# Kernel tuning notes

Measured on AMD Instinct MI355X. Metric: run time of the kernel, lower is better.

The kernel has to match this reference:

```python
"""Hybrid decoder block: parallel Mamba-2 SSD and S5 head groups sharing one input and one output projection, followed by a squared-ReLU MLP, with 16 Hymba-style meta tokens prepended.

Inputs: x (BATCH, SEQ, D_MODEL) float32, meta_tokens (N_META, D_MODEL), per-layer parameters stacked on a leading DEPTH axis, final norm gain (D_MODEL,).
Output: (BATCH, SEQ, D_MODEL).
"""
import math
import jax, jax.numpy as jnp
from jax import lax

D_MODEL = 1024
BATCH = 2
SEQ = 8192
DEPTH = 1

N_META = 16
D_MIX = 2 * D_MODEL
D_SSD = D_MIX // 2
SSD_HEAD_DIM = 64
SSD_HEADS = D_SSD // SSD_HEAD_DIM
SSD_GROUPS = 2
SSD_HEADS_PER_GROUP = SSD_HEADS // SSD_GROUPS
SSD_STATE = 128
SSD_CONV = 4
SSD_CHUNK = 256
D_XBC = D_SSD + 2 * SSD_GROUPS * SSD_STATE
D_S5 = D_MIX - D_SSD
S5_GROUP_WIDTH = 16
S5_GROUPS = D_S5 // S5_GROUP_WIDTH
S5_STATE = 64
D_FF = 4 * D_MODEL
D_IN_PROJ = D_SSD + D_XBC + SSD_HEADS + D_S5
NORM_EPS = 1e-5
DT_MIN = 0.001
DT_MAX = 0.1


def _rmsnorm(x, g):
    xf = x.astype(jnp.float32)
    y = xf * lax.rsqrt(jnp.mean(xf * xf, axis=-1, keepdims=True) + NORM_EPS)
    return (y * g.astype(jnp.float32)).astype(x.dtype)


def _causal_depthwise_conv(x, w, b):
    k, c = w.shape
    y = lax.conv_general_dilated(x, w[:, None, :].astype(x.dtype), window_strides=(1,), padding=[(k - 1, 0)], dimension_numbers=('NWC', 'WIO', 'NWC'), feature_group_count=c)
    return y + b.astype(x.dtype)


def _ssd_mixer(xbc, dt_raw, z, dt_bias, a_log, d_skip, g_norm):
    bsz, length, _ = xbc.shape
    f32 = jnp.float32
    xbc = xbc.astype(f32)
    x_in = xbc[..., :D_SSD]
    b_in = xbc[..., D_SSD:D_SSD + SSD_GROUPS * SSD_STATE]
    c_in = xbc[..., D_SSD + SSD_GROUPS * SSD_STATE:]
    dt = jax.nn.softplus(dt_raw.astype(f32) + dt_bias.astype(f32))
    front = SSD_CHUNK - N_META
    n_real_chunks = -(-(length - N_META) // SSD_CHUNK)
    total = SSD_CHUNK * (1 + n_real_chunks)
    back = total - front - length
    pad = lambda t: jnp.pad(t, ((0, 0), (front, back), (0, 0)))
    n_chunks = total // SSD_CHUNK
    shp = (bsz, n_chunks, SSD_CHUNK, SSD_GROUPS)
    xc = pad(x_in).reshape(shp + (SSD_HEADS_PER_GROUP, SSD_HEAD_DIM))
    bc = pad(b_in).reshape(shp + (SSD_STATE,))
    cc = pad(c_in).reshape(shp + (SSD_STATE,))
    dtc = pad(dt).reshape(shp + (SSD_HEADS_PER_GROUP,))
    a = -jnp.exp(a_log.astype(f32)).reshape(SSD_GROUPS, SSD_HEADS_PER_GROUP)
    a_cs = jnp.cumsum(dtc * a, axis=2)
    xdt = xc * dtc[..., None]
    causal = jnp.tril(jnp.ones((SSD_CHUNK, SSD_CHUNK), dtype=bool))[:, :, None, None]
    seg = a_cs[:, :, :, None] - a_cs[:, :, None, :]
    decay = jnp.exp(jnp.where(causal, seg, -jnp.inf))
    cb = jnp.einsum('bclgn,bcsgn->bclsg', cc, bc)
    y_diag = jnp.einsum('bclsg,bclsgr,bcsgrp->bclgrp', cb, decay, xdt)
    decay_to_end = jnp.exp(a_cs[:, :, -1:] - a_cs)
    chunk_states = jnp.einsum('bclgn,bclgr,bclgrp->bcgrpn', bc, decay_to_end, xdt)
    chunk_decay = jnp.exp(a_cs[:, :, -1])

    def step(state, inp):
        dec, st = inp
        return state * dec[..., None, None] + st, state

    init = jnp.zeros((bsz, SSD_GROUPS, SSD_HEADS_PER_GROUP, SSD_HEAD_DIM, SSD_STATE), f32)
    _, prev = lax.scan(step, init, (jnp.moveaxis(chunk_decay, 1, 0), jnp.moveaxis(chunk_states, 1, 0)))
    prev = jnp.moveaxis(prev, 0, 1)
    y_off = jnp.einsum('bclgn,bcgrpn,bclgr->bclgrp', cc, prev, jnp.exp(a_cs))
    d = d_skip.astype(f32).reshape(SSD_GROUPS, SSD_HEADS_PER_GROUP, 1)
    y = (y_diag + y_off + xc * d).reshape(bsz, total, D_SSD)[:, front:front + length]
    y = y * jax.nn.silu(z.astype(f32))
    return _rmsnorm(y, g_norm)


def _s5_mixer(u, lam_re, lam_im, log_step, b_re, b_im, c_re, c_im, d_skip, w_glu, b_glu, g_norm):
    bsz, length, _ = u.shape
    f32 = jnp.float32
    u = u.astype(f32).reshape(bsz, length, S5_GROUPS, S5_GROUP_WIDTH)
    lr = lam_re.astype(f32)
    li = lam_im.astype(f32)
    step = jnp.exp(log_step.astype(f32))[:, None]
    mag = jnp.exp(lr * step)
    ab_re = mag * jnp.cos(li * step)
    ab_im = mag * jnp.sin(li * step)
    den = lr * lr + li * li
    coef_re = ((ab_re - 1.0) * lr + ab_im * li) / den
    coef_im = (ab_im * lr - (ab_re - 1.0) * li) / den
    br = b_re.astype(f32)
    bi = b_im.astype(f32)
    bb_re = coef_re[..., None] * br - coef_im[..., None] * bi
    bb_im = coef_re[..., None] * bi + coef_im[..., None] * br
    bu_re = jnp.einsum('blgh,gph->blgp', u, bb_re)
    bu_im = jnp.einsum('blgh,gph->blgp', u, bb_im)
    a_re = jnp.broadcast_to(ab_re, (1, length) + ab_re.shape)
    a_im = jnp.broadcast_to(ab_im, (1, length) + ab_im.shape)

    def combine(e_i, e_j):
        ar_i, ai_i, br_i, bi_i = e_i
        ar_j, ai_j, br_j, bi_j = e_j
        return (ar_j * ar_i - ai_j * ai_i,
                ar_j * ai_i + ai_j * ar_i,
                ar_j * br_i - ai_j * bi_i + br_j,
                ar_j * bi_i + ai_j * br_i + bi_j)

    _, _, s_re, s_im = lax.associative_scan(combine, (a_re, a_im, bu_re, bu_im), axis=1)
    y = (jnp.einsum('blgp,ghp->blgh', s_re, c_re.astype(f32))
         - jnp.einsum('blgp,ghp->blgh', s_im, c_im.astype(f32))
         + u * d_skip.astype(f32))
    y = jax.nn.gelu(y.reshape(bsz, length, D_S5), approximate=False)
    v = y @ w_glu.astype(f32) + b_glu.astype(f32)
    y = v[..., :D_S5] * jax.nn.sigmoid(v[..., D_S5:])
    return _rmsnorm(y, g_norm)


def setup_inputs(seed: int = 0) -> dict:
    key = jax.random.key(seed)
    ks = jax.random.split(key, 32)
    f32 = jnp.float32
    nrm = lambda k, s, sc: jax.random.normal(k, s, f32) * sc
    gain = lambda k, s: 1.0 + 0.01 * jax.random.normal(k, s, f32)
    dt = jnp.exp(jax.random.uniform(ks[6], (DEPTH, SSD_HEADS), f32) * (math.log(DT_MAX) - math.log(DT_MIN)) + math.log(DT_MIN))
    dt = jnp.maximum(dt, 1e-4)
    dt_bias = dt + jnp.log(-jnp.expm1(-dt))
    n_idx = jnp.arange(S5_STATE, dtype=f32)
    return {
        'x': nrm(ks[0], (BATCH, SEQ, D_MODEL), 1.0),
        'meta_tokens': nrm(ks[1], (N_META, D_MODEL), 1.0),
        'g_mix': gain(ks[2], (DEPTH, D_MODEL)),
        'w_in': nrm(ks[3], (DEPTH, D_MODEL, D_IN_PROJ), D_MODEL ** -0.5),
        'conv_w': nrm(ks[4], (DEPTH, SSD_CONV, D_XBC), SSD_CONV ** -0.5),
        'conv_b': nrm(ks[5], (DEPTH, D_XBC), 0.01),
        'dt_bias': dt_bias,
        'a_log': jnp.log(jax.random.uniform(ks[7], (DEPTH, SSD_HEADS), f32, 1.0, 16.0)),
        'd_ssd': gain(ks[8], (DEPTH, SSD_HEADS)),
        'g_ssd': gain(ks[9], (DEPTH, D_SSD)),
        'lam_re': -0.5 + nrm(ks[10], (DEPTH, S5_GROUPS, S5_STATE), 0.01),
        'lam_im': math.pi * n_idx + nrm(ks[11], (DEPTH, S5_GROUPS, S5_STATE), 0.01),
        'log_step': jax.random.uniform(ks[12], (DEPTH, S5_GROUPS), f32, math.log(DT_MIN), math.log(DT_MAX)),
        'b_re': nrm(ks[13], (DEPTH, S5_GROUPS, S5_STATE, S5_GROUP_WIDTH), (2 * S5_GROUP_WIDTH) ** -0.5),
        'b_im': nrm(ks[14], (DEPTH, S5_GROUPS, S5_STATE, S5_GROUP_WIDTH), (2 * S5_GROUP_WIDTH) ** -0.5),
        'c_re': nrm(ks[15], (DEPTH, S5_GROUPS, S5_GROUP_WIDTH, S5_STATE), S5_STATE ** -0.5),
        'c_im': nrm(ks[16], (DEPTH, S5_GROUPS, S5_GROUP_WIDTH, S5_STATE), S5_STATE ** -0.5),
        'd_s5': nrm(ks[17], (DEPTH, S5_GROUPS, S5_GROUP_WIDTH), 1.0),
        'w_glu': nrm(ks[18], (DEPTH, D_S5, 2 * D_S5), D_S5 ** -0.5),
        'b_glu': nrm(ks[19], (DEPTH, 2 * D_S5), 0.01),
        'g_s5': gain(ks[20], (DEPTH, D_S5)),
        'w_out': nrm(ks[21], (DEPTH, D_MIX, D_MODEL), D_MIX ** -0.5),
        'g_mlp': gain(ks[22], (DEPTH, D_MODEL)),
        'w_up': nrm(ks[23], (DEPTH, D_MODEL, D_FF), D_MODEL ** -0.5),
        'w_down': nrm(ks[24], (DEPTH, D_FF, D_MODEL), D_FF ** -0.5),
        'g_final': gain(ks[25], (D_MODEL,)),
    }


def reference(x, meta_tokens, g_mix, w_in, conv_w, conv_b, dt_bias, a_log, d_ssd, g_ssd, lam_re, lam_im, log_step, b_re, b_im, c_re, c_im, d_s5, w_glu, b_glu, g_s5, w_out, g_mlp, w_up, w_down, g_final):
    bsz = x.shape[0]
    meta = jnp.broadcast_to(meta_tokens.astype(x.dtype)[None], (bsz, N_META, D_MODEL))
    h = jnp.concatenate([meta, x], axis=1)
    o_xbc = D_SSD
    o_dt = D_SSD + D_XBC
    o_u = o_dt + SSD_HEADS
    for layer in range(DEPTH):
        n = _rmsnorm(h, g_mix[layer])
        proj = n @ w_in[layer]
        z = proj[..., :o_xbc]
        xbc = jax.nn.silu(_causal_depthwise_conv(proj[..., o_xbc:o_dt], conv_w[layer], conv_b[layer]))
        dt_raw = proj[..., o_dt:o_u]
        u = proj[..., o_u:]
        y_ssd = _ssd_mixer(xbc, dt_raw, z, dt_bias[layer], a_log[layer], d_ssd[layer], g_ssd[layer])
        y_s5 = _s5_mixer(u, lam_re[layer], lam_im[layer], log_step[layer], b_re[layer], b_im[layer], c_re[layer], c_im[layer], d_s5[layer], w_glu[layer], b_glu[layer], g_s5[layer])
        mix = jnp.concatenate([y_ssd.astype(h.dtype), y_s5.astype(h.dtype)], axis=-1)
        h = h + mix @ w_out[layer]
        m = _rmsnorm(h, g_mlp[layer]) @ w_up[layer]
        h = h + jnp.square(jax.nn.relu(m)) @ w_down[layer]
    return _rmsnorm(h, g_final)[:, N_META:].astype(x.dtype)
```

## Files before the change

### kernel.hip

```cpp
#include <hip/hip_runtime.h>
#include <cstdio>
#include <cstdint>
namespace pg8 {
#define PG8_LAS __attribute__((address_space(3)))
typedef unsigned short bf16_t;
typedef short bf16x8 __attribute__((ext_vector_type(8)));
typedef float f32x4 __attribute__((ext_vector_type(4)));
typedef unsigned u32x4 __attribute__((ext_vector_type(4)));
constexpr int BM = 256, BK = 64, HALF = 128, HTB = HALF * BK * 2  , STAGE_BYTES = 8 * HTB, NXCD = 8, WGM = 8;

__host__ __device__ __forceinline__ int lds_byte(int r, int c) { const int st = (r >> 4) * 2 + (c >> 5), rr = r & 15, cc = c & 31, ob = rr * 64 + cc * 2; return st * 1024 + (ob ^ (((ob >> 9) & 1) << 5)); }
__host__ __device__ __forceinline__ void stage_rc(int b, int& R, int& C) { const int st = b / 1024, sb = b % 1024, swz = sb ^ (((sb >> 9) & 1) << 5); R = (st >> 1) * 16 + swz / 64; C = (st & 1) * 32 + (swz % 64) / 2; }
__host__ __device__ __forceinline__ int perm32(int rho) { const int n = rho >> 4, i = rho & 15; return 8 * (i >> 2) + 4 * n + (i & 3); }

struct Unit { int pm, pn, g, par, kh; };
struct Gemm { const bf16_t* A; const bf16_t* Bt; int M, N, K, lda, ldb; size_t gsA, gsB; size_t khA = 0, khB = 0; };

struct StaticOrder {
    int nM, nN, nwg, G, c;
    __host__ __device__ void init(int M, int N, int G_, int c_) { nM = M / BM; nN = N / BM; nwg = nM * nN; G = G_; c = c_; }
    __host__ __device__ bool next(int i, Unit& u) const {
        const long L = (long)i * G + c; if (L >= nwg) return false;
        int wgid = (int)L; { const int q = nwg / NXCD, r = nwg % NXCD, xcd = wgid % NXCD, off = wgid / NXCD; wgid = (xcd < r ? xcd * (q + 1) : r * (q + 1) + (xcd - r) * q) + off; }
        const int nig = WGM * nN, gid = wgid / nig, fm = gid * WGM, gsz = (nM - fm) < WGM ? (nM - fm) : WGM;
// ... 101 lines not shown
#pragma unroll
            for (int m = 0; m < 4; ++m) {
                const int r = rowb + ai * HALF + m * 16;
                f32x4 a0 = acc[ai][0][m][0] + ba0, a1 = acc[ai][0][m][1] + ba1; const f32x4 g0 = acc[ai][1][m][0] + bg0, g1 = acc[ai][1][m][1] + bg1;
#pragma unroll
                for (int e = 0; e < 4; ++e) { a0[e] *= sigm(g0[e]); a1[e] *= sigm(g1[e]); }
                *(u32x4*)(MIX + (size_t)r * 2048 + 1024 + oc) = pack8(a0, a1);
                float s = sum8sq(a0, a1); s += __shfl_xor(s, 16); s += __shfl_xor(s, 32);
                if (fq == 0) atomicAdd(SS5 + r, s);
            }
    }
};
struct EpiOut {
    static constexpr bool PERM = true, AFTER_DRAIN = false, HAS_MID = true;
    const float* X; float* H1; bf16_t* H1B; const float* SSS; const float* SS5; float* SSM;
    __device__ __forceinline__ void mid(f32x4 (&acc)[2][2][4][2], const Unit& u, int wr, int wc, int fr, int fq) const {
        const int rowb = u.pm * BM + wr * 64 + fr;
#pragma unroll
        for (int ai = 0; ai < 2; ++ai)
#pragma unroll
            for (int m = 0; m < 4; ++m) {
                const int r = rowb + ai * HALF + m * 16;
                const float ratio = sqrtf((SS5[r] * (1.0f / 1024.0f) + 1e-5f) / (SSS[r] * (1.0f / 1024.0f) + 1e-5f));
#pragma unroll
                for (int bj = 0; bj < 2; ++bj)
#pragma unroll
                    for (int n = 0; n < 2; ++n) acc[ai][bj][m][n] *= ratio;
                asm volatile("" ::: "memory");
            }
    }
    __device__ __forceinline__ void operator()(const f32x4 (&acc)[2][2][4][2], const Unit& u, int wr, int wc, int fr, int fq) const {
        EPI_ROWS_COLS
        const unsigned lane_off = (unsigned)(rowb * 1024 + u.pn * BM + colb);
        const char* xb = (const char*)X; char* hb = (char*)H1; char* bb = (char*)H1B;
#pragma unroll
        for (int ai = 0; ai < 2; ++ai)
#pragma unroll
            for (int m = 0; m < 4; ++m) {
                const int r = rowb + ai * HALF + m * 16;
                const float rs = 1.0f / sqrtf(SS5[r] * (1.0f / 1024.0f) + 1e-5f);
                float s = 0.f;
#pragma unroll
                for (int bj = 0; bj < 2; ++bj) {
                    const unsigned off = lane_off + (unsigned)(ai * 131072 + m * 16384 + bj * 128);
                    const f32x4 v0 = *(const f32x4*)(xb + off * 4u) + acc[ai][bj][m][0] * rs, v1 = *(const f32x4*)(xb + off * 4u + 16u) + acc[ai][bj][m][1] * rs;
                    *(f32x4*)(hb + off * 4u) = v0; *(f32x4*)(hb + off * 4u + 16u) = v1;
                    *(u32x4*)(bb + off * 2u) = pack8(v0, v1); s += sum8sq(v0, v1);
                }
                s += __shfl_xor(s, 16); s += __shfl_xor(s, 32);
                if (fq == 0) atomicAdd(SSM + r, s);
                asm volatile("" ::: "memory");
            }
    }
};
struct SplitKOrder {
    StaticOrder base;
    __device__ bool next(int i, Unit& u) const { if (!base.next(i >> 1, u)) return false; u.kh = i & 1; u.par = i & 1; return true; }
    __device__ __forceinline__ void a_ready(const Unit&) const {}
    __device__ __forceinline__ void done(const Unit&) const {}
};
struct EpiUp {
    static constexpr bool PERM = true, AFTER_DRAIN = false, HAS_MID = false;
    bf16_t* HB; const float* SSM;
    __device__ __forceinline__ void operator()(const f32x4 (&acc)[2][2][4][2], const Unit& u, int wr, int wc, int fr, int fq) const {
        EPI_ROWS_COLS
#pragma unroll
        for (int ai = 0; ai < 2; ++ai)
#pragma unroll
            for (int m = 0; m < 4; ++m) {
                const int r = rowb + ai * HALF + m * 16;
                const float rs = 1.0f / sqrtf(SSM[r] * (1.0f / 1024.0f) + 1e-5f);
#pragma unroll
                for (int bj = 0; bj < 2; ++bj) {
                    f32x4 v0 = acc[ai][bj][m][0] * rs, v1 = acc[ai][bj][m][1] * rs;
#pragma unroll
                    for (int e = 0; e < 4; ++e) { const float p = fmaxf(v0[e], 0.f), q = fmaxf(v1[e], 0.f); v0[e] = p * p; v1[e] = q * q; }
                    *(u32x4*)(HB + (size_t)r * 4096 + u.pn * BM + bj * HALF + colb) = pack8(v0, v1);
                }
            }
    }
};
struct EpiDown {
    static constexpr bool PERM = true, AFTER_DRAIN = false, HAS_MID = false;
    float* H; float* SSF;
    __device__ __forceinline__ void operator()(const f32x4 (&acc)[2][2][4][2], const Unit& u, int wr, int wc, int fr, int fq) const {
        EPI_ROWS_COLS
#pragma unroll
        for (int ai = 0; ai < 2; ++ai)
#pragma unroll
            for (int m = 0; m < 4; ++m) {
                const int r = rowb + ai * HALF + m * 16;
                float s = 0.f;
#pragma unroll
                for (int bj = 0; bj < 2; ++bj) {
                    const size_t off = (size_t)r * 1024 + u.pn * BM + bj * HALF + colb;
                    const f32x4 v0 = *(const f32x4*)(H + off) + acc[ai][bj][m][0], v1 = *(const f32x4*)(H + off + 4) + acc[ai][bj][m][1];
                    *(f32x4*)(H + off) = v0; *(f32x4*)(H + off + 4) = v1;
                    s += sum8sq(v0, v1);
                }
                s += __shfl_xor(s, 16); s += __shfl_xor(s, 32);
                if (fq == 0) atomicAdd(SSF + r, s);
            }
    }
};
struct BatchOrder {
    int nU, per_g, Ge, ce;
    __host__ __device__ void init(int nU_, int per_g_, int G, int w0, int c) { nU = nU_; per_g = per_g_; Ge = G - w0; ce = c - w0; }
    __device__ bool next(int i, Unit& u) const {
        if (ce < 0) return false;
        const long L = (long)i * Ge + ce; if (L >= nU) return false;
        u.g = __builtin_amdgcn_readfirstlane((int)L / per_g); u.pm = __builtin_amdgcn_readfirstlane((int)L % per_g); u.pn = 0; u.par = i & 1; u.kh = 0; return true;
    }
    __device__ __forceinline__ void a_ready(const Unit&) const {}
    __device__ __forceinline__ void done(const Unit&) const {}
};
template <class Epi, class Sched, bool ALIGN_EPI = false, bool SP2 = false>
__device__ __forceinline__ void gemm_phase(PG8_LAS unsigned char* lds, const Gemm g, const Sched& S, const Epi& E) {
    const int tid = threadIdx.x, wid = __builtin_amdgcn_readfirstlane(tid >> 6), lane = tid & 63, wr = wid >> 2, wc = wid & 3, fr = lane & 15, fq = lane >> 4;
    const int K = g.K, nt = K / BK;
    unsigned voffA[2], voffB[2];
#pragma unroll
    for (int i = 0; i < 2; ++i) { int R, C; stage_rc(tid * 16 + i * 8192, R, C); const int Rb = Epi::PERM ? ((R & ~31) + perm32(R & 31)) : R;
        voffA[i] = (unsigned)(R * g.lda + C) * 2u; voffB[i] = (unsigned)(Rb * g.ldb + C) * 2u; }
    const size_t kstep = (size_t)(BK * 2);
    const size_t hstepA = (size_t)HALF * g.lda * 2, hstepB = (size_t)HALF * g.ldb * 2;
    const size_t tstepA = 2 * hstepA, tstepB = 2 * hstepB;
    const unsigned ldsw = (unsigned)wid * 1024u;
    const int aoff = lds_byte(wr * 64 + fr, fq * 8), boff = lds_byte(wc * 32 + fr, fq * 8);
#define PG8_SA(b, h) (((b) * 2 + (h)) * HTB)
#define PG8_SB(b, h) ((4 + (b) * 2 + (h)) * HTB)
#define PG8_STAGE(bufoff, gbase, voff) do { _Pragma("unroll") for (int _i = 0; _i < 2; ++_i) \
        __builtin_amdgcn_global_load_lds((const unsigned*)((const char*)(gbase) + (voff)[_i]), (PG8_LAS unsigned*)(lds + (bufoff) + ldsw + _i * 8192), 16, 0, 0); } while (0)
#define PG8_LDA(dst, b, h) do { _Pragma("unroll") for (int m = 0; m < 4; ++m) _Pragma("unroll") for (int k = 0; k < 2; ++k) dst[m][k] = *(const PG8_LAS bf16x8*)(lds + PG8_SA(b, h) + aoff + m * 2048 + k * 1024); } while (0)
#define PG8_LDB(dst, b, h) do { _Pragma("unroll") for (int n = 0; n < 2; ++n) _Pragma("unroll") for (int k = 0; k < 2; ++k) dst[n][k] = *(const PG8_LAS bf16x8*)(lds + PG8_SB(b, h) + boff + n * 2048 + k * 1024); } while (0)
#define PG8_MMA(ai, bj, At, Bt) do { __builtin_amdgcn_s_setprio(1); _Pragma("unroll") for (int m = 0; m < 4; ++m) _Pragma("unroll") for (int n = 0; n < 2; ++n) _Pragma("unroll") for (int k = 0; k < 2; ++k) \
        acc[ai][bj][m][n] = __builtin_amdgcn_mfma_f32_16x16x32_bf16(Bt[n][k], At[m][k], acc[ai][bj][m][n], 0, 0, 0); __builtin_amdgcn_s_setprio(0); } while (0)
#define PG8_WAIT_V(n) asm volatile("s_waitcnt vmcnt(" #n ")" ::: "memory")
#define PG8_WAIT_L(n) asm volatile("s_waitcnt lgkmcnt(" #n ")" ::: "memory")
#define PG8_BAR __builtin_amdgcn_s_barrier()
#define PG8_SCHED __builtin_amdgcn_sched_barrier(0)
    Unit cur, nxt; int ui = 0;
    if (!S.next(0, cur)) return;
    f32x4 acc[2][2][4][2];
#pragma unroll
    for (int a = 0; a < 2; ++a)
#pragma unroll
        for (int b = 0; b < 2; ++b)
#pragma unroll
            for (int m = 0; m < 4; ++m)
#pragma unroll
                for (int n = 0; n < 2; ++n) acc[a][b][m][n] = (f32x4){0.f, 0.f, 0.f, 0.f};
    bf16x8 At[4][2], B0[2][2], B1[2][2];
    const char* cA = (const char*)g.A + (size_t)cur.g * g.gsA + (size_t)cur.pm * tstepA + (size_t)cur.kh * g.khA; const char* cB = (const char*)g.Bt + (size_t)cur.g * g.gsB + (size_t)cur.pn * tstepB + (size_t)cur.kh * g.khB;
    S.a_ready(cur);
    if constexpr (SP2) {
        PG8_STAGE(PG8_SB(0, 0), cB, voffB); PG8_STAGE(PG8_SB(0, 1), cB + hstepB, voffB); PG8_STAGE(PG8_SA(0, 0), cA, voffA); PG8_STAGE(PG8_SA(0, 1), cA + hstepA, voffA);
        if (wr == 1) PG8_BAR;
        PG8_WAIT_V(2); PG8_BAR;
        PG8_STAGE(PG8_SB(1, 0), cB + kstep, voffB); PG8_STAGE(PG8_SA(1, 0), cA + kstep, voffA); PG8_STAGE(PG8_SB(1, 1), cB + hstepB + kstep, voffB);
        PG8_WAIT_V(6); PG8_BAR;
    } else {
        PG8_STAGE(PG8_SB(0, 0), cB, voffB); PG8_STAGE(PG8_SA(0, 0), cA, voffA); PG8_STAGE(PG8_SB(0, 1), cB + hstepB, voffB); PG8_STAGE(PG8_SA(0, 1), cA + hstepA, voffA);
        if (wr == 1) PG8_BAR;
        PG8_WAIT_V(4); PG8_BAR;
        PG8_STAGE(PG8_SB(1, 0), cB + kstep, voffB); PG8_STAGE(PG8_SA(1, 0), cA + kstep, voffA); PG8_STAGE(PG8_SB(1, 1), cB + hstepB + kstep, voffB);
        PG8_WAIT_V(6); PG8_BAR;
    }
    for (;;) {
        const bool has_next = S.next(ui + 1, nxt);
        const char* nA = has_next ? (const char*)g.A + (size_t)nxt.g * g.gsA + (size_t)nxt.pm * tstepA + (size_t)nxt.kh * g.khA : cA; const char* nB = has_next ? (const char*)g.Bt + (size_t)nxt.g * g.gsB + (size_t)nxt.pn * tstepB + (size_t)nxt.kh * g.khB : cB;
        for (int t = 0; t < nt; t += 2) {
            const bool last = (t == nt - 2);
            const char* a1 = cA + (size_t)(t + 1) * kstep;
            const char* a2 = last ? nA : cA + (size_t)(t + 2) * kstep; const char* b2 = last ? nB : cB + (size_t)(t + 2) * kstep;
            const char* a3 = a2 + kstep; const char* b3 = b2 + kstep;
            if (last && has_next) S.a_ready(nxt);
            if constexpr (SP2) {
            PG8_LDB(B0, 0, 0); PG8_LDB(B1, 0, 1); PG8_SCHED; PG8_LDA(At, 0, 0); PG8_STAGE(PG8_SA(1, 1), a1 + hstepA, voffA);
            PG8_WAIT_V(8); PG8_WAIT_L(0); PG8_BAR; PG8_MMA(0, 0, At, B0); PG8_MMA(0, 1, At, B1); PG8_BAR; PG8_SCHED;
            PG8_LDA(At, 0, 1); PG8_STAGE(PG8_SB(0, 0), b2, voffB); PG8_STAGE(PG8_SB(0, 1), b2 + hstepB, voffB); PG8_STAGE(PG8_SA(0, 0), a2, voffA);
            PG8_WAIT_V(8); PG8_WAIT_L(0); PG8_BAR; PG8_MMA(1, 0, At, B0); PG8_MMA(1, 1, At, B1); PG8_BAR; PG8_SCHED;
            PG8_LDB(B0, 1, 0); PG8_LDB(B1, 1, 1); PG8_SCHED; PG8_LDA(At, 1, 0); PG8_STAGE(PG8_SA(0, 1), a2 + hstepA, voffA);
            PG8_WAIT_V(8); PG8_WAIT_L(0); PG8_BAR; PG8_MMA(0, 0, At, B0); PG8_MMA(0, 1, At, B1); PG8_BAR; PG8_SCHED;
            PG8_LDA(At, 1, 1); PG8_STAGE(PG8_SB(1, 0), b3, voffB); PG8_STAGE(PG8_SB(1, 1), b3 + hstepB, voffB); PG8_STAGE(PG8_SA(1, 0), a3, voffA);
// ... 332 lines not shown

__device__ __forceinline__ int chunk_row(int q, int tok) {
    if (q == 0) return tok < 240 ? -1 : MR + (tok - 240);
    const int b = (q - 1) >> 5, c = (q - 1) & 31;
    if (tok < 0 && c == 0) return MR + 16 + tok;
    return b * 8192 + c * 256 + tok;
}
__device__ __forceinline__ float silu_(float x) { return x * __builtin_amdgcn_rcpf(1.0f + ex2(-1.44269504f * x)); }
__device__ __forceinline__ void p2_conv_unit(const Args& a, int q, int blk, unsigned char* lds, int tid) {
    unsigned char* ws = a.ws;
    bf16* IN = (bf16*)lds;
    bf16* OT = (bf16*)(lds + 40960);
    const bf16* XBCP = (const bf16*)(ws + WS_XBCP);
    const int ch0 = blk * 64;
    for (int pc = tid; pc < 259 * 8; pc += NT) { const int rr = pc >> 3, c8 = (pc & 7) * 8; const int row = chunk_row(q, rr - 3);
        v4u v = (v4u){0u, 0u, 0u, 0u}; if (row >= 0) v = *(const v4u*)(XBCP + (size_t)row * 1536 + ch0 + c8);
        *(v4u*)(IN + rr * 64 + c8) = v; }
    __syncthreads();
    const float* cw = a.in[I_CONVW]; const float* cb = a.in[I_CONVB];
    const bool is_x = blk < 16, is_b = blk >= 16 && blk < 20;
    if (!is_x) {
        bf16* dst = (bf16*)(ws + (is_b ? WS_BTK : WS_CT)) + (size_t)q * 65536 + (is_b ? (blk - 16) : (blk - 20)) * 64;
        for (int pc = tid; pc < 256 * 8; pc += NT) { const int tok = pc >> 3, c8 = (pc & 7) * 8; float o[8];
            const bool zero = (q == 0 && tok < 240);
#pragma unroll
            for (int j = 0; j < 8; ++j) o[j] = cb[ch0 + c8 + j];
#pragma unroll
            for (int k = 0; k < 4; ++k) { const v4u v = *(const v4u*)(IN + (tok + k) * 64 + c8); const unsigned w[4] = {v.x, v.y, v.z, v.w};
#pragma unroll
                for (int j = 0; j < 4; ++j) { o[2 * j] += cw[k * 1536 + ch0 + c8 + 2 * j] * bflo(w[j]); o[2 * j + 1] += cw[k * 1536 + ch0 + c8 + 2 * j + 1] * bfhi(w[j]); } }
#pragma unroll
            for (int j = 0; j < 8; ++j) o[j] = zero ? 0.f : silu_(o[j]);
            v4u ov; ov.x = pk2(o[0], o[1]); ov.y = pk2(o[2], o[3]); ov.z = pk2(o[4], o[5]); ov.w = pk2(o[6], o[7]);
            *(v4u*)(dst + (size_t)tok * 256 + c8) = ov; }
    }
    if (is_x || is_b) {
        for (int it = tid; it < 64 * 32; it += NT) { const int ch = it & 63, t0 = (it >> 6) * 8; float wk[4], in[11], o[8]; const float bias = cb[ch0 + ch];
#pragma unroll
            for (int k = 0; k < 4; ++k) wk[k] = cw[k * 1536 + ch0 + ch];
#pragma unroll
            for (int j = 0; j < 11; ++j) in[j] = bf2f(IN[(t0 + j) * 64 + ch]);
#pragma unroll
            for (int j = 0; j < 8; ++j) { const float v = bias + wk[0] * in[j] + wk[1] * in[j + 1] + wk[2] * in[j + 2] + wk[3] * in[j + 3]; o[j] = (q == 0 && t0 + j < 240) ? 0.f : silu_(v); }
            v4u ov; ov.x = pk2(o[0], o[1]); ov.y = pk2(o[2], o[3]); ov.z = pk2(o[4], o[5]); ov.w = pk2(o[6], o[7]);
            *(v4u*)(OT + ch * 264 + t0) = ov; }
        __syncthreads();
        bf16* dst = is_x ? (bf16*)(ws + WS_XF) + ((size_t)q * 1024 + ch0) * 256 : (bf16*)(ws + WS_BF) + ((size_t)q * 256 + (blk - 16) * 64) * 256;
        for (int pc = tid; pc < 64 * 32; pc += NT) { const int ch = pc >> 5, t8 = (pc & 31) * 8; *(v4u*)(dst + (size_t)ch * 256 + t8) = *(const v4u*)(OT + ch * 264 + t8); }
    }
    __syncthreads();
}
__device__ __forceinline__ void p2_dt_item(const Args& a, int q, int h, int lane) {
    unsigned char* ws = a.ws; const float* DTRAW = (const float*)(ws + WS_DTRAW);
    const float bias = a.in[I_DTB][h], A = -expf(a.in[I_ALOG][h]);
    float dt[4], cs[4]; float run = 0.f;
#pragma unroll
    for (int j = 0; j < 4; ++j) { const int tok = 4 * lane + j; const int row = chunk_row(q, tok);
        float d = 0.f; if (row >= 0) { const float x = DTRAW[(size_t)row * 16 + h] + bias; d = fmaxf(x, 0.f) + __logf(1.0f + expf_(-fabsf(x))); }
        dt[j] = d; run += d * A; cs[j] = run; }
    float incl = run;
#pragma unroll
    for (int o = 1; o < 64; o <<= 1) { const float t = __shfl_up(incl, o); if (lane >= o) incl += t; }
    const float excl = incl - run;
    float* DT = (float*)(ws + WS_DT) + ((size_t)q * 16 + h) * 256 + 4 * lane; float* ACS = (float*)(ws + WS_ACS) + ((size_t)q * 16 + h) * 256 + 4 * lane;
    *(f32x4*)DT = (f32x4){dt[0], dt[1], dt[2], dt[3]}; *(f32x4*)ACS = (f32x4){cs[0] + excl, cs[1] + excl, cs[2] + excl, cs[3] + excl};
    if (lane == 63) ((float*)(ws + WS_DEC))[q * 16 + h] = expf_(cs[3] + excl);
}

#define MFMA16(A, B, C) __builtin_amdgcn_mfma_f32_16x16x32_bf16(A, B, C, 0, 0, 0)
__device__ __forceinline__ void p3_states_unit(const Args& a, int q, int g, int tid) {
    unsigned char* ws = a.ws; const int lane = tid & 63, r = tid >> 6, h = g * 8 + r, fr = lane & 15, fq = lane >> 4;
    const bf16* XF = (const bf16*)(ws + WS_XF) + ((size_t)q * 1024 + h * 64) * 256;
    const bf16* BF = (const bf16*)(ws + WS_BF) + ((size_t)q * 256 + g * 128) * 256;
    const float* DT = (const float*)(ws + WS_DT) + ((size_t)q * 16 + h) * 256; const float* ACS = (const float*)(ws + WS_ACS) + ((size_t)q * 16 + h) * 256;
    const float alast = ACS[255];
    bf16* ST = (bf16*)(ws + WS_ST) + ((size_t)q * 16 + h) * 8192;
#pragma unroll 1
    for (int nh = 0; nh < 2; ++nh) {
        f32x4 acc[4][4];
#pragma unroll
        for (int i = 0; i < 4; ++i)
#pragma unroll
            for (int j = 0; j < 4; ++j) acc[i][j] = (f32x4){0.f, 0.f, 0.f, 0.f};
#pragma unroll 1
        for (int kb = 0; kb < 8; ++kb) {
            const int s0 = kb * 32 + fq * 8;
            float w[8];
            { const f32x4 d0 = *(const f32x4*)(DT + s0), d1 = *(const f32x4*)(DT + s0 + 4), c0 = *(const f32x4*)(ACS + s0), c1 = *(const f32x4*)(ACS + s0 + 4);
#pragma unroll
              for (int j = 0; j < 4; ++j) { w[j] = expf_(alast - c0[j]) * d0[j]; w[4 + j] = expf_(alast - c1[j]) * d1[j]; } }
            bf16x8 Af[4], Bf[4];
#pragma unroll
            for (int i = 0; i < 4; ++i) { const v4u v = *(const v4u*)(XF + (size_t)(i * 16 + fr) * 256 + s0);
                v4u o; o.x = pk2(bflo(v.x) * w[0], bfhi(v.x) * w[1]); o.y = pk2(bflo(v.y) * w[2], bfhi(v.y) * w[3]); o.z = pk2(bflo(v.z) * w[4], bfhi(v.z) * w[5]); o.w = pk2(bflo(v.w) * w[6], bfhi(v.w) * w[7]);
                Af[i] = __builtin_bit_cast(bf16x8, o); }
#pragma unroll
            for (int j = 0; j < 4; ++j) Bf[j] = *(const bf16x8*)(BF + (size_t)((nh * 4 + j) * 16 + fr) * 256 + s0);
#pragma unroll
            for (int i = 0; i < 4; ++i)
#pragma unroll
                for (int j = 0; j < 4; ++j) acc[i][j] = MFMA16(Af[i], Bf[j], acc[i][j]);
        }
#pragma unroll
        for (int i = 0; i < 4; ++i)
#pragma unroll
            for (int j = 0; j < 4; ++j)
#pragma unroll
                for (int e = 0; e < 4; ++e) ST[(i * 16 + fq * 4 + e) * 128 + (nh * 4 + j) * 16 + fr] = (bf16)f2bf(acc[i][j][e]);
    }
}

__device__ __forceinline__ void p4_ssd_scan_item(const Args& a, int item, int tid) {
    unsigned char* ws = a.ws; const int e = item * 2048 + tid * 4;
    const int b = e >> 17, hpn = e & 131071, h = hpn >> 13;
    const bf16* ST = (const bf16*)(ws + WS_ST); bf16* PREV = (bf16*)(ws + WS_PREV); const float* DEC = (const float*)(ws + WS_DEC);
    v2u st[32]; float dec[32];
    st[0] = *(const v2u*)(ST + hpn); dec[0] = 0.f;
#pragma unroll
    for (int k = 1; k < 32; ++k) { const int q = b * 32 + k; st[k] = *(const v2u*)(ST + (size_t)q * 131072 + hpn); dec[k] = DEC[q * 16 + h]; }
    float s0 = bflo(st[0].x), s1 = bfhi(st[0].x), s2 = bflo(st[0].y), s3 = bfhi(st[0].y);
#pragma unroll
    for (int c = 0; c < 32; ++c) {
        v2u o; o.x = pk2(s0, s1); o.y = pk2(s2, s3); *(v2u*)(PREV + (size_t)(b * 32 + c) * 131072 + hpn) = o;
        if (c < 31) { const float d = dec[c + 1]; const v2u v = st[c + 1];
            s0 = s0 * d + bflo(v.x); s1 = s1 * d + bfhi(v.x); s2 = s2 * d + bflo(v.y); s3 = s3 * d + bfhi(v.y); }
    }
}
__device__ __forceinline__ void p4_s5_scan_item(const Args& a, int item, unsigned char* lds, int tid) {
    unsigned char* ws = a.ws; const int b = item >> 7, g = (item >> 1) & 63, p = (item & 1) * 32 + (tid & 31), seg = tid >> 5;
    const f32x2 a1 = ((const f32x2*)(ws + WS_A1))[g * 64 + p], a16 = ((const f32x2*)(ws + WS_A16))[g * 64 + p];
    const f32x2* Bb = (const f32x2*)(ws + WS_BBAR) + (size_t)(g * 64 + p) * 16;
    const bf16* UM = (const bf16*)(ws + WS_UMETA);
    const f32x2* SE = (const f32x2*)(ws + WS_SEND) + ((size_t)(g * 1024 + b * 512 + seg * 32) * 64 + p);
    f32x2 se[32];
#pragma unroll
    for (int j = 0; j < 32; ++j) se[j] = SE[(size_t)j * 64];
    float sr = 0.f, si = 0.f;
    for (int s = 0; s < 16; ++s) { float br = 0.f, bi = 0.f;
#pragma unroll
        for (int h = 0; h < 16; ++h) { const float u = bf2f(UM[s * 1024 + g * 16 + h]); const f32x2 bb = Bb[h]; br += bb.x * u; bi += bb.y * u; }
        const float nr = a1.x * sr - a1.y * si + br, ni = a1.x * si + a1.y * sr + bi; sr = nr; si = ni; }
    float er = 0.f, ei = 0.f;
#pragma unroll
    for (int j = 0; j < 32; ++j) { const float nr = a16.x * er - a16.y * ei + se[j].x, ni = a16.x * ei + a16.y * er + se[j].y; er = nr; ei = ni; }
    f32x2* EL = (f32x2*)lds;
    EL[seg * 32 + (tid & 31)] = (f32x2){er, ei};
    float pr = a16.x, pi = a16.y;
#pragma unroll
    for (int k = 0; k < 5; ++k) { const float nr = pr * pr - pi * pi, ni = 2.f * pr * pi; pr = nr; pi = ni; }
    __syncthreads();
    for (int k = 0; k < seg; ++k) { const f32x2 ek = EL[k * 32 + (tid & 31)]; const float nr = pr * sr - pi * si + ek.x, ni = pr * si + pi * sr + ek.y; sr = nr; si = ni; }
    unsigned* UA = (unsigned*)((bf16*)(ws + WS_UA) + ((size_t)(g * 1024 + b * 512 + seg * 32) * 384 + 256 + 2 * p));
#pragma unroll
    for (int j = 0; j < 32; ++j) { UA[(size_t)j * 192] = pk2(sr, si);
        const float nr = a16.x * sr - a16.y * si + se[j].x, ni = a16.x * si + a16.y * sr + se[j].y; sr = nr; si = ni; }
    __syncthreads();
}

__device__ __forceinline__ void p5_ssd_out_unit(const Args& a, int q, int g, int half, unsigned char* lds, int tid) {
    unsigned char* ws = a.ws; const int lane = tid & 63, r = tid >> 6, h = g * 8 + r, fr = lane & 15, fq = lane >> 4;
    bf16* CBs = (bf16*)lds;
    float* ACSs = (float*)(lds + 256 * 264 * 2);
    float* DTs = ACSs + 8 * 256;
    const bf16* CT = (const bf16*)(ws + WS_CT) + (size_t)q * 65536 + g * 128;
    const bf16* BTK = (const bf16*)(ws + WS_BTK) + (size_t)q * 65536 + g * 128;
    for (int i = tid; i < 2048; i += NT) { ACSs[i] = ((const float*)(ws + WS_ACS))[((size_t)q * 16 + g * 8) * 256 + i]; DTs[i] = ((const float*)(ws + WS_DT))[((size_t)q * 16 + g * 8) * 256 + i]; }
    {
        int cnt = 0;
#pragma unroll 1
        for (int ti = 0; ti < 8; ++ti) {
            const int lt = half ? 4 + ti : (ti < 4 ? ti : 8 + ti);
#pragma unroll 1
            for (int stl = 0; stl <= lt; ++stl, ++cnt) {
                if ((cnt & 7) != r) continue;
                f32x4 c = (f32x4){0.f, 0.f, 0.f, 0.f};
#pragma unroll
                for (int k = 0; k < 4; ++k) { const bf16x8 Af = *(const bf16x8*)(CT + (size_t)(lt * 16 + fr) * 256 + k * 32 + fq * 8);
                    const bf16x8 Bf = *(const bf16x8*)(BTK + (size_t)(stl * 16 + fr) * 256 + k * 32 + fq * 8); c = MFMA16(Af, Bf, c); }
#pragma unroll
                for (int e = 0; e < 4; ++e) CBs[(lt * 16 + fq * 4 + e) * 264 + stl * 16 + fr] = (bf16)f2bf(c[e]);
            }
        }
    }
    __syncthreads();
    const bf16* XF = (const bf16*)(ws + WS_XF) + ((size_t)q * 1024 + h * 64) * 256;
    const bf16* PREV = (const bf16*)(ws + WS_PREV) + ((size_t)(q - 1) * 16 + h) * 8192;
    const float* acs = ACSs + r * 256; const float* dts = DTs + r * 256;
    const float dsk = a.in[I_DSSD][h];
    const int b = (q - 1) >> 5, c = (q - 1) & 31; const int m0 = b * 8192 + c * 256;
    bf16* MIX = (bf16*)(ws + WS_MIX); float* SSS = (float*)(ws + WS_SS);
#pragma unroll 1
    for (int lbi = 0; lbi < 2; ++lbi) {
        const int lb = half ? 1 + lbi : 3 * lbi;
        f32x4 acc[4][4];
#pragma unroll
        for (int i = 0; i < 4; ++i)
#pragma unroll
            for (int j = 0; j < 4; ++j) acc[i][j] = (f32x4){0.f, 0.f, 0.f, 0.f};
#pragma unroll 1
        for (int k = 0; k < 4; ++k) { bf16x8 Af[4], Bf[4];
#pragma unroll
            for (int i = 0; i < 4; ++i) Af[i] = *(const bf16x8*)(CT + (size_t)(lb * 64 + i * 16 + fr) * 256 + k * 32 + fq * 8);
#pragma unroll
            for (int j = 0; j < 4; ++j) Bf[j] = *(const bf16x8*)(PREV + (size_t)(j * 16 + fr) * 128 + k * 32 + fq * 8);
#pragma unroll
            for (int i = 0; i < 4; ++i)
#pragma unroll
                for (int j = 0; j < 4; ++j) acc[i][j] = MFMA16(Af[i], Bf[j], acc[i][j]); }
#pragma unroll
        for (int i = 0; i < 4; ++i)
#pragma unroll
            for (int e = 0; e < 4; ++e) { const float sc = expf_(acs[lb * 64 + i * 16 + fq * 4 + e]);
#pragma unroll
                for (int j = 0; j < 4; ++j) acc[i][j][e] *= sc; }
        const int nsb = 2 * lb + 2;
#pragma unroll 1
        for (int sb = 0; sb < nsb; ++sb) {
            const int s0 = sb * 32 + fq * 8;
            bf16x8 Bf[4];
#pragma unroll
            for (int j = 0; j < 4; ++j) Bf[j] = *(const bf16x8*)(XF + (size_t)(j * 16 + fr) * 256 + s0);
            float as[8], ds[8];
#pragma unroll
            for (int j = 0; j < 8; ++j) { as[j] = acs[s0 + j]; ds[j] = dts[s0 + j]; }
#pragma unroll
            for (int i = 0; i < 4; ++i) {
                const int l = lb * 64 + i * 16 + fr;
                if (sb * 32 > lb * 64 + i * 16 + 15) continue;
                const float al = acs[l];
                const v4u v = *(const v4u*)(CBs + l * 264 + s0); const unsigned w4[4] = {v.x, v.y, v.z, v.w}; float pv[8];
#pragma unroll
                for (int j = 0; j < 4; ++j) {
                    const float p0 = bflo(w4[j]) * expf_(fminf(al - as[2 * j], 0.f)) * ds[2 * j], p1 = bfhi(w4[j]) * expf_(fminf(al - as[2 * j + 1], 0.f)) * ds[2 * j + 1];
                    pv[2 * j] = (s0 + 2 * j <= l) ? p0 : 0.f; pv[2 * j + 1] = (s0 + 2 * j + 1 <= l) ? p1 : 0.f; }
                v4u o; o.x = pk2(pv[0], pv[1]); o.y = pk2(pv[2], pv[3]); o.z = pk2(pv[4], pv[5]); o.w = pk2(pv[6], pv[7]);
                const bf16x8 Af = __builtin_bit_cast(bf16x8, o);
#pragma unroll
                for (int j = 0; j < 4; ++j) acc[i][j] = MFMA16(Af, Bf[j], acc[i][j]);
            }
        }
#pragma unroll
        for (int i = 0; i < 4; ++i) {
            const int l0 = lb * 64 + i * 16 + fq * 4; float ssq[4] = {0.f, 0.f, 0.f, 0.f};
#pragma unroll
            for (int j = 0; j < 4; ++j) {
                const int p = j * 16 + fr; const v2u xv = *(const v2u*)(XF + (size_t)p * 256 + l0);
                const float xs[4] = {bflo(xv.x), bfhi(xv.x), bflo(xv.y), bfhi(xv.y)};
#pragma unroll
                for (int e = 0; e < 4; ++e) { bf16* zp = MIX + (size_t)(m0 + l0 + e) * 2048 + h * 64 + p; const float z = bf2f(*zp);
                    const float y = (acc[i][j][e] + dsk * xs[e]) * silu_(z); *zp = (bf16)f2bf(y); ssq[e] += y * y; }
            }
#pragma unroll
            for (int e = 0; e < 4; ++e) { float s = ssq[e]; s += __shfl_xor(s, 1); s += __shfl_xor(s, 2); s += __shfl_xor(s, 4); s += __shfl_xor(s, 8);
                if (fr == 0) atomicAdd(SSS + m0 + l0 + e, s); }
        }
    }
    __syncthreads();
}

__device__ __forceinline__ void p10_final(const Args& a, int tid, int G) {
    const int lane = tid & 63, wave = tid >> 6; const int gw = blockIdx.x * NWAVES + wave, NGW = G * NWAVES;
    const float* SSF = (const float*)(a.ws + WS_SS) + 3 * 16384; const f32x4* gf = (const f32x4*)a.in[I_GFIN] + lane;
    for (int m = gw; m < MR; m += NGW) { f32x4* row = (f32x4*)(a.out + (size_t)m * 1024) + lane; const float rs = 1.0f / sqrtf(SSF[m] * (1.0f / 1024.0f) + EPS);
#pragma unroll
        for (int j = 0; j < 4; ++j) row[64 * j] = row[64 * j] * rs * gf[64 * j]; }
}

__global__ void __launch_bounds__(NT, 2) fwd_kernel(Args args) {
    extern __shared__ __attribute__((aligned(16))) unsigned char lds[];
    cg::grid_group grid = cg::this_grid();
    const int tid = threadIdx.x, G = gridDim.x, bx = blockIdx.x;
    unsigned char* ws = args.ws;
    PG8_LAS unsigned char* ldsl = (PG8_LAS unsigned char*)lds;
    const int lo = args.ph_lo, hi = args.ph_hi;
#ifndef SKIPMASK
#define SKIPMASK 0
#endif
#define IN(k) (!((SKIPMASK >> (k)) & 1) && lo <= (k) && (k) < hi)
    volatile LAS unsigned* bst = (volatile LAS unsigned*)(ldsl + 155136);
    if (tid < 2) bst[tid] = 0u;
    __syncthreads();
    XcdBarrier xbar = xcd_barrier_post((unsigned*)(ws + WS_BAR), bst);
#define SEAM(k) do { if (IN(k) && IN((k) + 1)) { if ((k) == 0) grid.sync(); else xcd_barrier(xbar); } } while (0)
    float* SS = (float*)(ws + WS_SS);
    if (IN(0)) { const int tid = pg8::fresh_tid(); p0_prologue(args, lds, tid, G); }
    SEAM(0);
    if (IN(1)) {
        pg8::Gemm g{(const bf16*)(ws + WS_XN), (const bf16*)(ws + WS_WIN), MP, NIN, 1024, 1024, 1024, 0, 0}; pg8::StaticOrder S; S.init(MP, NIN, G, bx);
        pg8::EpiInProj E{(bf16*)(ws + WS_MIX), (bf16*)(ws + WS_XBCP), (bf16*)(ws + WS_UA), (bf16*)(ws + WS_UMETA), (float*)(ws + WS_DTRAW)};
        pg8::gemm_phase<pg8::EpiInProj, pg8::StaticOrder, true, true>(ldsl, g, S, E);
    }
    SEAM(1);
    if (IN(2)) {
        const int tid = pg8::fresh_tid(), wave = tid >> 6, lane = tid & 63;
        for (int u = bx; u < NQ * 24; u += G) p2_conv_unit(args, u / 24, u % 24, lds, tid);
        for (int it = bx * NWAVES + wave; it < NQ * 16; it += G * NWAVES) p2_dt_item(args, it >> 4, it & 15, lane);
    }
    SEAM(2);
    const int nS3 = (G / 2 < 126) ? G / 2 : 126;
    if (IN(3)) {
        const int tid = pg8::fresh_tid();
        if (bx < nS3) { for (int u = bx; u < 126; u += nS3) { const int qi = u >> 1; p3_states_unit(args, qi < 32 ? qi : qi + 1, u & 1, tid); } }
        pg8::Gemm g{(const bf16*)(ws + WS_UA), (const bf16*)(ws + WS_TE5), 1024, 256, 256, 384, 256, (size_t)1024 * 384 * 2, (size_t)256 * 256 * 2};
        pg8::BatchOrder S; S.init(256, 4, G, nS3, bx);
        pg8::EpiS5a E{(float*)(ws + WS_SEND)};
        pg8::gemm_phase<pg8::EpiS5a, pg8::BatchOrder, true, true>(ldsl, g, S, E);
    }
    SEAM(3);
    if (IN(4)) {
        const int tid = pg8::fresh_tid();
        for (int it = bx; it < 384; it += G) { if (it < 256) p4_s5_scan_item(args, it, lds, tid); else p4_ssd_scan_item(args, it - 256, tid); }
    }
    SEAM(4);
    if (IN(5)) {
        const int tid = pg8::fresh_tid();
#ifndef NO_SSDOUT
        for (int u = bx; u < 256; u += G) p5_ssd_out_unit(args, 1 + (u >> 2), (u >> 1) & 1, u & 1, lds, tid);
        __syncthreads();
#endif
        pg8::Gemm g{(const bf16*)(ws + WS_UA), (const bf16*)(ws + WS_TB5), 1024, 256, 384, 384, 384, (size_t)1024 * 384 * 2, (size_t)256 * 384 * 2};
        pg8::BatchOrder S; S.init(256, 4, G, 0, bx);
        pg8::EpiS5b E{(bf16*)(ws + WS_Y5)};
        pg8::gemm_phase<pg8::EpiS5b, pg8::BatchOrder, true, true>(ldsl, g, S, E);
    }
    SEAM(5);
    if (IN(6)) {
        const int tid = pg8::fresh_tid();
        p6_weights(args, lds, tid, G);
        pg8::Gemm g{(const bf16*)(ws + WS_Y5), (const bf16*)(ws + WS_WGLU), MR, 2048, 1024, 1024, 1024, 0, 0}; pg8::StaticOrder S; S.init(MR, 2048, G, bx);
        pg8::EpiGlu E{(bf16*)(ws + WS_MIX), args.in[I_BGLU], SS + 16384};
        pg8::gemm_phase<pg8::EpiGlu, pg8::StaticOrder, true, true>(ldsl, g, S, E);
    }
    SEAM(6);
    if (IN(7)) {
        pg8::Gemm g{(const bf16*)(ws + WS_MIX), (const bf16*)(ws + WS_WOUT), MR, 1024, 1024, 2048, 2048, 0, 0, (size_t)1024 * 2, (size_t)1024 * 2};
        pg8::SplitKOrder S; S.base.init(MR, 1024, G, bx);
        pg8::EpiOut E{args.in[I_X], args.out, (bf16*)(ws + WS_H1B), SS, SS + 16384, SS + 2 * 16384};
        pg8::gemm_phase<pg8::EpiOut, pg8::SplitKOrder, true, true>(ldsl, g, S, E);
    }
    SEAM(7);
    if (IN(8)) {
        pg8::Gemm g{(const bf16*)(ws + WS_H1B), (const bf16*)(ws + WS_WUP), MR, 4096, 1024, 1024, 1024, 0, 0}; pg8::StaticOrder S; S.init(MR, 4096, G, bx);
        pg8::EpiUp E{(bf16*)(ws + WS_HB), SS + 2 * 16384};
        pg8::gemm_phase<pg8::EpiUp, pg8::StaticOrder, true, true>(ldsl, g, S, E);
    }
    SEAM(8);
    if (IN(9)) {
        pg8::Gemm g{(const bf16*)(ws + WS_HB), (const bf16*)(ws + WS_WDN), MR, 1024, 4096, 4096, 4096, 0, 0}; pg8::StaticOrder S; S.init(MR, 1024, G, bx);
        pg8::EpiDown E{args.out, SS + 3 * 16384};
        pg8::gemm_phase<pg8::EpiDown, pg8::StaticOrder, true, true>(ldsl, g, S, E);
    }
    SEAM(9);
    if (IN(10)) { const int tid = pg8::fresh_tid(); p10_final(args, tid, G); }
#undef IN
#undef SEAM
}

#ifndef N_LAUNCHES
#define N_LAUNCHES 1
#endif
extern "C" void kernel_launch(void* const* d_in, const int* in_sizes, int n_in, void* d_out, int out_size, void* d_ws, size_t ws_size, hipStream_t stream) {
    static int grid = 0;
    if (grid == 0) {
        int dev = 0, cus = 0, per_cu = 0;
        hipGetDevice(&dev); hipDeviceGetAttribute(&cus, hipDeviceAttributeMultiprocessorCount, dev);
        hipFuncSetAttribute((const void*)fwd_kernel, hipFuncAttributeMaxDynamicSharedMemorySize, LDS_BYTES);
        hipOccupancyMaxActiveBlocksPerMultiprocessor(&per_cu, (const void*)fwd_kernel, NT, LDS_BYTES);
        if (per_cu < 1) { fprintf(stderr, "occupancy query says %d blocks per CU\n", per_cu); per_cu = 1; }
        grid = cus * 1;
        (void)hipGetLastError();
    }
    hipMemsetAsync((char*)d_ws + WS_BAR, 0, 16384, stream);
    Args a{};
    for (int i = 0; i < 26; ++i) a.in[i] = (const float*)d_in[i];
    a.out = (float*)d_out; a.ws = (unsigned char*)d_ws;
    if (N_LAUNCHES == 1) {
        a.ph_lo = 0; a.ph_hi = 11;
        void* args[] = {&a};
        hipError_t e = hipLaunchCooperativeKernel((const void*)fwd_kernel, dim3(grid), dim3(NT), args, LDS_BYTES, stream);
        if (e != hipSuccess) fprintf(stderr, "cooperative launch failed: %s (grid %d)\n", hipGetErrorString(e), grid);
    } else {
        for (int p = 0; p < 11; ++p) { a.ph_lo = p; a.ph_hi = p + 1; hipLaunchKernelGGL(fwd_kernel, dim3(grid), dim3(NT), LDS_BYTES, stream, a); }
    }
}
```

Measured before the change: 904.4 us.

## Fuse final RMSNorm into down-proj epilogue and transpose SSD MFMA outputs

The down-projection epilogue can now keep the residual sum in registers. It waits on a per-row-block counter until every column tile has added its sum of squares, then writes the final normalized output directly. This removes the last grid barrier and the separate final-norm pass, at the cost of a spin-wait that depends on all 256 workgroups being co-resident. Separately, the SSD state and output MFMAs swap operand order so results can be stored as packed vectors, the D-skip term is folded into the diagonal of the intra-chunk matrix, and the S5 input loads are vectorized with hoisted B coefficients.

```diff
diff --git a/kernel.hip b/kernel.hip
--- a/kernel.hip
+++ b/kernel.hip
@@ -207,9 +207,12 @@
 };
 struct EpiDown {
     static constexpr bool PERM = true, AFTER_DRAIN = false, HAS_MID = false;
-    float* H; float* SSF;
-    __device__ __forceinline__ void operator()(const f32x4 (&acc)[2][2][4][2], const Unit& u, int wr, int wc, int fr, int fq) const {
+    float* H; float* SSF; unsigned* pcnt; const float* gfin; int fused;
+    __device__ __forceinline__ void operator()(const f32x4 (&acc_)[2][2][4][2], const Unit& u, int wr, int wc, int fr, int fq) const {
+        f32x4 (&acc)[2][2][4][2] = const_cast<f32x4 (&)[2][2][4][2]>(acc_);
         EPI_ROWS_COLS
+        const unsigned lane_off = (unsigned)(rowb * 1024 + u.pn * BM + colb);
+        char* hb = (char*)H;
 #pragma unroll
         for (int ai = 0; ai < 2; ++ai)
 #pragma unroll
@@ -218,13 +221,36 @@
                 float s = 0.f;
 #pragma unroll
                 for (int bj = 0; bj < 2; ++bj) {
-                    const size_t off = (size_t)r * 1024 + u.pn * BM + bj * HALF + colb;
-                    const f32x4 v0 = *(const f32x4*)(H + off) + acc[ai][bj][m][0], v1 = *(const f32x4*)(H + off + 4) + acc[ai][bj][m][1];
-                    *(f32x4*)(H + off) = v0; *(f32x4*)(H + off + 4) = v1;
+                    const unsigned off = lane_off + (unsigned)(ai * 131072 + m * 16384 + bj * 128);
+                    const f32x4 v0 = *(const f32x4*)(hb + off * 4u) + acc[ai][bj][m][0], v1 = *(const f32x4*)(hb + off * 4u + 16u) + acc[ai][bj][m][1];
+                    if (fused) { acc[ai][bj][m][0] = v0; acc[ai][bj][m][1] = v1; } else { *(f32x4*)(hb + off * 4u) = v0; *(f32x4*)(hb + off * 4u + 16u) = v1; }
                     s += sum8sq(v0, v1);
                 }
                 s += __shfl_xor(s, 16); s += __shfl_xor(s, 32);
                 if (fq == 0) atomicAdd(SSF + r, s);
+                asm volatile("" ::: "memory");
+            }
+        if (!fused) return;
+        asm volatile("s_waitcnt vmcnt(0)" ::: "memory");
+        unsigned* cw = pcnt + 4 * u.pm;
+        if (fr == 0 && fq == 0) __hip_atomic_fetch_add(cw, 1u, __ATOMIC_RELAXED, __HIP_MEMORY_SCOPE_AGENT);
+        while (__hip_atomic_load(cw, __ATOMIC_RELAXED, __HIP_MEMORY_SCOPE_AGENT) < 32u) __builtin_amdgcn_s_sleep(4);
+        asm volatile("" ::: "memory");
+        f32x4 gv[2][2];
+#pragma unroll
+        for (int bj = 0; bj < 2; ++bj) { gv[bj][0] = *(const f32x4*)(gfin + u.pn * BM + bj * HALF + colb); gv[bj][1] = *(const f32x4*)(gfin + u.pn * BM + bj * HALF + colb + 4); }
+#pragma unroll
+        for (int ai = 0; ai < 2; ++ai)
+#pragma unroll
+            for (int m = 0; m < 4; ++m) {
+                const int r = rowb + ai * HALF + m * 16;
+                const float ssum = __builtin_bit_cast(float, __hip_atomic_load((const unsigned*)(SSF + r), __ATOMIC_RELAXED, __HIP_MEMORY_SCOPE_AGENT));
+                const float rs = 1.0f / sqrtf(ssum * (1.0f / 1024.0f) + 1e-5f);
+#pragma unroll
+                for (int bj = 0; bj < 2; ++bj) {
+                    const unsigned off = lane_off + (unsigned)(ai * 131072 + m * 16384 + bj * 128);
+                    *(f32x4*)(hb + off * 4u) = acc[ai][bj][m][0] * rs * gv[bj][0]; *(f32x4*)(hb + off * 4u + 16u) = acc[ai][bj][m][1] * rs * gv[bj][1];
+                }
             }
     }
 };
@@ -723,7 +749,7 @@
         for (int i = 0; i < 4; ++i)
 #pragma unroll
             for (int j = 0; j < 4; ++j) acc[i][j] = (f32x4){0.f, 0.f, 0.f, 0.f};
-#pragma unroll 1
+#pragma unroll 2
         for (int kb = 0; kb < 8; ++kb) {
             const int s0 = kb * 32 + fq * 8;
             float w[8];
@@ -740,14 +766,13 @@
 #pragma unroll
             for (int i = 0; i < 4; ++i)
 #pragma unroll
-                for (int j = 0; j < 4; ++j) acc[i][j] = MFMA16(Af[i], Bf[j], acc[i][j]);
+                for (int j = 0; j < 4; ++j) acc[i][j] = MFMA16(Bf[j], Af[i], acc[i][j]);
         }
 #pragma unroll
         for (int i = 0; i < 4; ++i)
 #pragma unroll
-            for (int j = 0; j < 4; ++j)
-#pragma unroll
-                for (int e = 0; e < 4; ++e) ST[(i * 16 + fq * 4 + e) * 128 + (nh * 4 + j) * 16 + fr] = (bf16)f2bf(acc[i][j][e]);
+            for (int j = 0; j < 4; ++j) { v2u o; o.x = pk2(acc[i][j][0], acc[i][j][1]); o.y = pk2(acc[i][j][2], acc[i][j][3]);
+                *(v2u*)(ST + (i * 16 + fr) * 128 + (nh * 4 + j) * 16 + fq * 4) = o; }
     }
 }
 
@@ -777,9 +802,13 @@
 #pragma unroll
     for (int j = 0; j < 32; ++j) se[j] = SE[(size_t)j * 64];
     float sr = 0.f, si = 0.f;
+    f32x2 bbv[16];
+#pragma unroll
+    for (int h = 0; h < 16; ++h) bbv[h] = Bb[h];
     for (int s = 0; s < 16; ++s) { float br = 0.f, bi = 0.f;
-#pragma unroll
-        for (int h = 0; h < 16; ++h) { const float u = bf2f(UM[s * 1024 + g * 16 + h]); const f32x2 bb = Bb[h]; br += bb.x * u; bi += bb.y * u; }
+        const v4u u0 = *(const v4u*)(UM + s * 1024 + g * 16), u1 = *(const v4u*)(UM + s * 1024 + g * 16 + 8); const unsigned uw[8] = {u0.x, u0.y, u0.z, u0.w, u1.x, u1.y, u1.z, u1.w};
+#pragma unroll
+        for (int h = 0; h < 16; ++h) { const float u = (h & 1) ? bfhi(uw[h >> 1]) : bflo(uw[h >> 1]); const f32x2 bb = bbv[h]; br += bb.x * u; bi += bb.y * u; }
         const float nr = a1.x * sr - a1.y * si + br, ni = a1.x * si + a1.y * sr + bi; sr = nr; si = ni; }
     float er = 0.f, ei = 0.f;
 #pragma unroll
@@ -847,13 +876,11 @@
 #pragma unroll
             for (int i = 0; i < 4; ++i)
 #pragma unroll
-                for (int j = 0; j < 4; ++j) acc[i][j] = MFMA16(Af[i], Bf[j], acc[i][j]); }
-#pragma unroll
-        for (int i = 0; i < 4; ++i)
-#pragma unroll
-            for (int e = 0; e < 4; ++e) { const float sc = expf_(acs[lb * 64 + i * 16 + fq * 4 + e]);
-#pragma unroll
-                for (int j = 0; j < 4; ++j) acc[i][j][e] *= sc; }
+                for (int j = 0; j < 4; ++j) acc[i][j] = MFMA16(Bf[j], Af[i], acc[i][j]); }
+#pragma unroll
+        for (int i = 0; i < 4; ++i) { const float sc = expf_(acs[lb * 64 + i * 16 + fr]);
+#pragma unroll
+            for (int j = 0; j < 4; ++j) acc[i][j] *= sc; }
         const int nsb = 2 * lb + 2;
 #pragma unroll 1
         for (int sb = 0; sb < nsb; ++sb) {
@@ -873,27 +900,27 @@
 #pragma unroll
                 for (int j = 0; j < 4; ++j) {
                     const float p0 = bflo(w4[j]) * expf_(fminf(al - as[2 * j], 0.f)) * ds[2 * j], p1 = bfhi(w4[j]) * expf_(fminf(al - as[2 * j + 1], 0.f)) * ds[2 * j + 1];
-                    pv[2 * j] = (s0 + 2 * j <= l) ? p0 : 0.f; pv[2 * j + 1] = (s0 + 2 * j + 1 <= l) ? p1 : 0.f; }
+                    const int sa = s0 + 2 * j, sbq = sa + 1;
+                    pv[2 * j] = (sa < l) ? p0 : (sa == l ? p0 + dsk : 0.f); pv[2 * j + 1] = (sbq < l) ? p1 : (sbq == l ? p1 + dsk : 0.f); }
                 v4u o; o.x = pk2(pv[0], pv[1]); o.y = pk2(pv[2], pv[3]); o.z = pk2(pv[4], pv[5]); o.w = pk2(pv[6], pv[7]);
                 const bf16x8 Af = __builtin_bit_cast(bf16x8, o);
 #pragma unroll
-                for (int j = 0; j < 4; ++j) acc[i][j] = MFMA16(Af, Bf[j], acc[i][j]);
+                for (int j = 0; j < 4; ++j) acc[i][j] = MFMA16(Bf[j], Af, acc[i][j]);
             }
         }
 #pragma unroll
         for (int i = 0; i < 4; ++i) {
-            const int l0 = lb * 64 + i * 16 + fq * 4; float ssq[4] = {0.f, 0.f, 0.f, 0.f};
+            const int l = lb * 64 + i * 16 + fr; float ssq = 0.f;
+            bf16* zrow = MIX + (size_t)(m0 + l) * 2048 + h * 64 + fq * 4;
 #pragma unroll
             for (int j = 0; j < 4; ++j) {
-                const int p = j * 16 + fr; const v2u xv = *(const v2u*)(XF + (size_t)p * 256 + l0);
-                const float xs[4] = {bflo(xv.x), bfhi(xv.x), bflo(xv.y), bfhi(xv.y)};
-#pragma unroll
-                for (int e = 0; e < 4; ++e) { bf16* zp = MIX + (size_t)(m0 + l0 + e) * 2048 + h * 64 + p; const float z = bf2f(*zp);
-                    const float y = (acc[i][j][e] + dsk * xs[e]) * silu_(z); *zp = (bf16)f2bf(y); ssq[e] += y * y; }
-            }
-#pragma unroll
-            for (int e = 0; e < 4; ++e) { float s = ssq[e]; s += __shfl_xor(s, 1); s += __shfl_xor(s, 2); s += __shfl_xor(s, 4); s += __shfl_xor(s, 8);
-                if (fr == 0) atomicAdd(SSS + m0 + l0 + e, s); }
+                const v2u zv = *(const v2u*)(zrow + j * 16);
+                const float y0 = acc[i][j][0] * silu_(bflo(zv.x)), y1 = acc[i][j][1] * silu_(bfhi(zv.x)), y2 = acc[i][j][2] * silu_(bflo(zv.y)), y3 = acc[i][j][3] * silu_(bfhi(zv.y));
+                v2u o; o.x = pk2(y0, y1); o.y = pk2(y2, y3); *(v2u*)(zrow + j * 16) = o;
+                ssq += (y0 * y0 + y1 * y1) + (y2 * y2 + y3 * y3);
+            }
+            ssq += __shfl_xor(ssq, 16); ssq += __shfl_xor(ssq, 32);
+            if (fq == 0) atomicAdd(SSS + m0 + l, ssq);
         }
     }
     __syncthreads();
@@ -986,13 +1013,16 @@
         pg8::gemm_phase<pg8::EpiUp, pg8::StaticOrder, true, true>(ldsl, g, S, E);
     }
     SEAM(8);
+    const int fused_fin = (G == 256 && lo <= 9 && hi >= 11) ? 1 : 0;
     if (IN(9)) {
         pg8::Gemm g{(const bf16*)(ws + WS_HB), (const bf16*)(ws + WS_WDN), MR, 1024, 4096, 4096, 4096, 0, 0}; pg8::StaticOrder S; S.init(MR, 1024, G, bx);
-        pg8::EpiDown E{args.out, SS + 3 * 16384};
+        pg8::EpiDown E{args.out, SS + 3 * 16384, (unsigned*)(ws + WS_BAR) + 3584, args.in[I_GFIN], fused_fin};
         pg8::gemm_phase<pg8::EpiDown, pg8::StaticOrder, true, true>(ldsl, g, S, E);
     }
-    SEAM(9);
-    if (IN(10)) { const int tid = pg8::fresh_tid(); p10_final(args, tid, G); }
+    if (!fused_fin) {
+        SEAM(9);
+        if (IN(10)) { const int tid = pg8::fresh_tid(); p10_final(args, tid, G); }
+    }
 #undef IN
 #undef SEAM
 }
```

Result: no change. 900.8 us (-0.4%).
